# Kernel optimization log

Measured on AMD Instinct MI355X. Metric: run time of the kernel, lower is better.

Reference implementation:

```python
import jax
import jax.numpy as jnp
from jax import lax

D_MODEL = 2048
BATCH = 2
SEQ = 4096
DEPTH = 2

N_MIXERS = 2
ATT_HEADS = 16
ATT_HEAD_DIM = D_MODEL // ATT_HEADS
DILATED_PATTERNS = ((128, 1), (512, 4), (2048, 16))
ATT_BLOCK = 128
LSTM_HEADS = 4
LSTM_V_DIM = D_MODEL // LSTM_HEADS
LSTM_QK_DIM = LSTM_V_DIM // 2
LSTM_QK_WIDTH = LSTM_HEADS * LSTM_QK_DIM
LSTM_IN_WIDTH = 2 * LSTM_QK_WIDTH + 2 * D_MODEL + 2 * LSTM_HEADS
LSTM_CHUNK = 64
LSTM_CONV = 4
FFN_DIM = ((8 * D_MODEL // 3 + 255) // 256) * 256
FFN_CONV = 3
NORM_EPS = 1e-6


def rms_norm(x, g):
    xf = x.astype(jnp.float32)
    y = xf * lax.rsqrt(jnp.mean(xf * xf, axis=-1, keepdims=True) + NORM_EPS)
    return y * g.astype(jnp.float32)


def causal_dwconv(x, w, b):
    K = w.shape[0]
    S = x.shape[1]
    xp = jnp.pad(x, ((0, 0), (K - 1, 0), (0, 0)))
    y = b
    for j in range(K):
        y = y + w[j] * xp[:, j:j + S]
    return y


def dilated_branch(q, k, v, window, dil):
    B, H, S, hd = q.shape
    n_sub = -(-S // dil)
    nb = -(-n_sub // ATT_BLOCK)
    lp = nb * ATT_BLOCK
    pad = lp * dil - S

    def to_blocks(t):
        t = jnp.pad(t, ((0, 0), (0, 0), (0, pad), (0, 0)))
        t = t.reshape(B, H, lp, dil, hd).transpose(0, 1, 3, 2, 4)
        return t.reshape(B, H, dil, nb, ATT_BLOCK, hd)

    def with_prev(t):
        prev = jnp.pad(t[:, :, :, :-1], ((0, 0), (0, 0), (0, 0), (1, 0), (0, 0), (0, 0)))
        return jnp.concatenate([prev, t], axis=4)

    qb = to_blocks(q)
    kb = with_prev(to_blocks(k))
    vb = with_prev(to_blocks(v))
    s = jnp.einsum('bhrnid,bhrnjd->bhrnij', qb, kb)
    i = jnp.arange(ATT_BLOCK)[:, None]
    j = jnp.arange(2 * ATT_BLOCK)[None, :]
    dist = ATT_BLOCK + i - j
    band = (dist >= 0) & (dist <= window // dil)
    has_prev = (jnp.arange(nb) > 0)[:, None, None] | (j >= ATT_BLOCK)[None]
    valid = band[None] & has_prev
    s = jnp.where(valid, s, -jnp.inf)
    mx = jnp.max(s, axis=-1, keepdims=True)
    p = jnp.exp(s - mx)
    den = jnp.sum(p, axis=-1)
    o = jnp.einsum('bhrnij,bhrnjd->bhrnid', p, vb) / den[..., None]
    lse = mx[..., 0] + jnp.log(den)
    o = o.reshape(B, H, dil, lp, hd).transpose(0, 1, 3, 2, 4).reshape(B, H, lp * dil, hd)[:, :, :S]
    lse = lse.reshape(B, H, dil, lp).transpose(0, 1, 3, 2).reshape(B, H, lp * dil)[:, :, :S]
    return o, lse


def dilated_attention(x, norm_g, w_qkv, q_gain, k_gain, w_o):
    B, S, _ = x.shape
    h = rms_norm(x, norm_g).astype(x.dtype)
    z = (h @ w_qkv).reshape(B, S, 3, ATT_HEADS, ATT_HEAD_DIM)
    z = z.astype(jnp.float32).transpose(2, 0, 3, 1, 4)
    q = rms_norm(z[0], q_gain) * (ATT_HEAD_DIM ** -0.5)
    k = rms_norm(z[1], k_gain)
    v = z[2]
    outs = []
    lses = []
    for window, dil in DILATED_PATTERNS:
        o, l = dilated_branch(q, k, v, window, dil)
        outs.append(o)
        lses.append(l)
    wts = jax.nn.softmax(jnp.stack(lses), axis=0)
    o = jnp.einsum('gbhs,gbhsd->bshd', wts, jnp.stack(outs)).reshape(B, S, D_MODEL)
    return o.astype(x.dtype) @ w_o


def mlstm_mixer(x, norm_g, w_in, gate_bias, conv_w, conv_b, head_gain, w_out):
    B, S, _ = x.shape
    H, dk, dv, L = LSTM_HEADS, LSTM_QK_DIM, LSTM_V_DIM, LSTM_CHUNK
    QKW = LSTM_QK_WIDTH
    h = rms_norm(x, norm_g).astype(x.dtype)
    z = h @ w_in
    qk = jax.nn.silu(causal_dwconv(z[..., :2 * QKW], conv_w, conv_b)).astype(jnp.float32)
    q = qk[..., :QKW].reshape(B, S, H, dk).transpose(0, 2, 1, 3)
    k = qk[..., QKW:].reshape(B, S, H, dk).transpose(0, 2, 1, 3) * (dk ** -0.5)
    v = z[..., 2 * QKW:2 * QKW + D_MODEL].astype(jnp.float32).reshape(B, S, H, dv).transpose(0, 2, 1, 3)
    o_gate = jax.nn.sigmoid(z[..., 2 * QKW + D_MODEL:2 * QKW + 2 * D_MODEL].astype(jnp.float32))
    gates = (z[..., 2 * QKW + 2 * D_MODEL:].astype(jnp.float32) + gate_bias.astype(jnp.float32)).transpose(0, 2, 1)
    log_i = gates[:, :H]
    log_f = jax.nn.log_sigmoid(gates[:, H:])
    nc = S // L

    def chunks(t):
        return jnp.moveaxis(t.reshape((B, H, nc, L) + t.shape[3:]), 2, 0)

    causal = jnp.tril(jnp.ones((L, L), dtype=bool))

    def step(carry, inp):
        C, n, m = carry
        qc, kc, vc, lic, lfc = inp
        b = jnp.cumsum(lfc, axis=-1)
        D = jnp.where(causal, b[..., :, None] - b[..., None, :] + lic[..., None, :], -jnp.inf)
        g = b + m[..., None]
        m_t = jnp.maximum(g, jnp.max(D, axis=-1))
        P = jnp.exp(D - m_t[..., None])
        inter = jnp.exp(g - m_t)
        W = P * jnp.einsum('bhld,bhsd->bhls', qc, kc)
        num = inter[..., None] * jnp.einsum('bhld,bhde->bhle', qc, C) + jnp.einsum('bhls,bhse->bhle', W, vc)
        den = inter * jnp.einsum('bhld,bhd->bhl', qc, n) + jnp.sum(W, axis=-1)
        h_c = num / jnp.maximum(jnp.abs(den), jnp.exp(-m_t))[..., None]
        bL = b[..., -1]
        a = bL[..., None] - b + lic
        m_new = jnp.maximum(bL + m, jnp.max(a, axis=-1))
        decay = jnp.exp(bL + m - m_new)
        wts = jnp.exp(a - m_new[..., None])
        C_new = decay[..., None, None] * C + jnp.einsum('bhs,bhsd,bhse->bhde', wts, kc, vc)
        n_new = decay[..., None] * n + jnp.einsum('bhs,bhsd->bhd', wts, kc)
        return (C_new, n_new, m_new), h_c

    init = (jnp.zeros((B, H, dk, dv), jnp.float32), jnp.zeros((B, H, dk), jnp.float32), jnp.zeros((B, H), jnp.float32))
    _, hs = lax.scan(step, init, (chunks(q), chunks(k), chunks(v), chunks(log_i), chunks(log_f)))
    hs = jnp.moveaxis(hs, 0, 2).reshape(B, H, S, dv).transpose(0, 2, 1, 3)
    hs = rms_norm(hs, head_gain.reshape(H, dv)).reshape(B, S, D_MODEL) * o_gate
    return hs.astype(x.dtype) @ w_out


def conv_ffn(x, norm_g, w_up, conv_w, conv_b, w_down):
    h = rms_norm(x, norm_g).astype(x.dtype)
    u = causal_dwconv(h @ w_up, conv_w, conv_b)
    gate = u[..., :FFN_DIM]
    up = u[..., FFN_DIM:]
    return (jax.nn.silu(gate) * up) @ w_down


def setup_inputs(seed: int = 0) -> dict:
    key = jax.random.key(seed)
    ks = jax.random.split(key, 24)
    n_a = (DEPTH + 1) // 2
    n_b = DEPTH // 2
    res = (2 * DEPTH) ** -0.5
    f32 = jnp.float32

    def nrm(k, shape, scale):
        return scale * jax.random.normal(k, shape, f32)

    def gain(k, shape):
        return 1.0 + nrm(k, shape, 0.05)

    def conv_init(k, n, width, ch):
        ident = jnp.zeros((width, ch), f32).at[width - 1].set(1.0)
        return ident[None] + nrm(k, (n, width, ch), 0.3)

    x = jax.random.normal(ks[0], (BATCH, SEQ, D_MODEL), f32)
    lstm_gate_bias = jnp.concatenate([
        nrm(ks[8], (n_b, LSTM_HEADS), 0.1),
        jnp.linspace(3.0, 6.0, LSTM_HEADS, dtype=f32)[None] + nrm(ks[9], (n_b, LSTM_HEADS), 0.1)], axis=1)
    return {
        'x': x,
        'attn_norm': gain(ks[1], (n_a, D_MODEL)),
        'attn_w_qkv': nrm(ks[2], (n_a, D_MODEL, 3 * D_MODEL), D_MODEL ** -0.5),
        'attn_q_gain': gain(ks[3], (n_a, ATT_HEAD_DIM)),
        'attn_k_gain': gain(ks[4], (n_a, ATT_HEAD_DIM)),
        'attn_w_o': nrm(ks[5], (n_a, D_MODEL, D_MODEL), res * D_MODEL ** -0.5),
        'lstm_norm': gain(ks[6], (n_b, D_MODEL)),
        'lstm_w_in': nrm(ks[7], (n_b, D_MODEL, LSTM_IN_WIDTH), D_MODEL ** -0.5),
        'lstm_gate_bias': lstm_gate_bias,
        'lstm_conv_w': conv_init(ks[10], n_b, LSTM_CONV, 2 * LSTM_QK_WIDTH),
        'lstm_conv_b': nrm(ks[11], (n_b, 2 * LSTM_QK_WIDTH), 0.01),
        'lstm_head_gain': gain(ks[12], (n_b, D_MODEL)),
        'lstm_w_out': nrm(ks[13], (n_b, D_MODEL, D_MODEL), res * D_MODEL ** -0.5),
        'ffn_norm': gain(ks[14], (DEPTH, D_MODEL)),
        'ffn_w_up': nrm(ks[15], (DEPTH, D_MODEL, 2 * FFN_DIM), D_MODEL ** -0.5),
        'ffn_conv_w': conv_init(ks[16], DEPTH, FFN_CONV, 2 * FFN_DIM),
        'ffn_conv_b': nrm(ks[17], (DEPTH, 2 * FFN_DIM), 0.01),
        'ffn_w_down': nrm(ks[18], (DEPTH, FFN_DIM, D_MODEL), res * FFN_DIM ** -0.5),
    }


def reference(x, attn_norm, attn_w_qkv, attn_q_gain, attn_k_gain, attn_w_o,
              lstm_norm, lstm_w_in, lstm_gate_bias, lstm_conv_w, lstm_conv_b, lstm_head_gain, lstm_w_out,
              ffn_norm, ffn_w_up, ffn_conv_w, ffn_conv_b, ffn_w_down):
    for i in range(DEPTH):
        j = i // N_MIXERS
        if i % N_MIXERS == 0:
            x = x + dilated_attention(x, attn_norm[j], attn_w_qkv[j], attn_q_gain[j], attn_k_gain[j], attn_w_o[j])
        else:
            x = x + mlstm_mixer(x, lstm_norm[j], lstm_w_in[j], lstm_gate_bias[j], lstm_conv_w[j],
                                lstm_conv_b[j], lstm_head_gain[j], lstm_w_out[j])
        x = x + conv_ffn(x, ffn_norm[i], ffn_w_up[i], ffn_conv_w[i], ffn_conv_b[i], ffn_w_down[i])
    return x
```

## Files before the change

### kernel.hip

```cpp
#include <hip/hip_runtime.h>
#include <cstdio>
#include <cstdint>
#include <cstring>

namespace pg8 {
#define PG8_LAS __attribute__((address_space(3)))
typedef unsigned short bf16_t;
typedef short bf16x8 __attribute__((ext_vector_type(8)));
typedef float f32x4 __attribute__((ext_vector_type(4)));
typedef unsigned u32x4 __attribute__((ext_vector_type(4)));
constexpr int BM = 256, BK = 64, HALF = 128, HTB = HALF * BK * 2  , STAGE_BYTES = 8 * HTB, NXCD = 8, WGM = 8;

__host__ __device__ __forceinline__ int lds_byte(int r, int c) { const int st = (r >> 4) * 2 + (c >> 5), rr = r & 15, cc = c & 31, ob = rr * 64 + cc * 2; return st * 1024 + (ob ^ (((ob >> 9) & 1) << 5)); }
__host__ __device__ __forceinline__ void stage_rc(int b, int& R, int& C) { const int st = b / 1024, sb = b % 1024, swz = sb ^ (((sb >> 9) & 1) << 5); R = (st >> 1) * 16 + swz / 64; C = (st & 1) * 32 + (swz % 64) / 2; }
__host__ __device__ __forceinline__ int perm32(int rho) { const int n = rho >> 4, i = rho & 15; return 8 * (i >> 2) + 4 * n + (i & 3); }

struct Unit { int pm, pn; };
struct Gemm { const bf16_t* A; const bf16_t* Bt; int M, N, K; };

struct StaticOrder {
    int nM, nN, nwg, G, c;
    __host__ __device__ void init(int M, int N, int G_, int c_) { nM = M / BM; nN = N / BM; nwg = nM * nN; G = G_; c = c_; }
    __host__ __device__ void init_tiles(int nM_, int nN_, int G_, int c_) { nM = nM_; nN = nN_; nwg = nM * nN; G = G_; c = c_; }
    __host__ __device__ bool next(int i, Unit& u) const {
// ... 179 lines not shown
    static __host__ __device__ __forceinline__ int b_row0(int pn) { return (pn / TPS) * SEQL + (pn % TPS) * TSTRIDE - 2; }
    bf16_t* G; const float* cw; const float* cb; PG8_LAS float* xl;
    __device__ __forceinline__ void operator()(f32x4 (&acc)[2][2][4][2], const Unit& u, int wr, int wc, int fr, int fq, int ui) const {
        const int wid = wr * 4 + wc, lane = fq * 16 + fr, seq = u.pn / TPS, tbase = (u.pn % TPS) * TSTRIDE - 2;
        PG8_LAS unsigned* tails = (PG8_LAS unsigned*)xl; PG8_LAS unsigned short* ob = (PG8_LAS unsigned short*)(xl + 2048) + wid * 512; PG8_LAS float* coef = xl + 4096; const PG8_LAS float* rsl = xl + 5120 + 256 * ui;
#pragma unroll
        for (int bj = 0; bj < 2; ++bj) { const f32x4 r0 = *(const PG8_LAS f32x4*)(rsl + 128 * bj + 32 * wc + 8 * fq), r1 = *(const PG8_LAS f32x4*)(rsl + 128 * bj + 32 * wc + 8 * fq + 4);
#pragma unroll
            for (int ai = 0; ai < 2; ++ai)
#pragma unroll
                for (int m = 0; m < 4; ++m) { acc[ai][bj][m][0] = acc[ai][bj][m][0] * r0; acc[ai][bj][m][1] = acc[ai][bj][m][1] * r1; } }
        if (fq == 3) {
#pragma unroll
            for (int bj = 0; bj < 2; ++bj)
#pragma unroll
                for (int ai = 0; ai < 2; ++ai)
#pragma unroll
                    for (int m = 0; m < 4; ++m) tails[((wid * 2 + bj) * 8 + ai * 4 + m) * 16 + fr] = cvt_pk_bf16(acc[ai][bj][m][1][2], acc[ai][bj][m][1][3]);
        }
        { const int tid_ = threadIdx.x; if (tid_ < 256) { const int a_ = tid_ >> 5, c_ = tid_ & 31, up_ = a_ >> 2, j_ = a_ & 3;
            const float* src = (j_ < 3 ? cw + j_ * 2 * FF : cb) + up_ * FF + 128 * u.pm + 4 * c_;
            *(PG8_LAS f32x4*)(coef + a_ * 128 + 4 * c_) = *(const f32x4*)src; } }
        asm volatile("s_waitcnt lgkmcnt(0)" ::: "memory"); __builtin_amdgcn_s_barrier(); asm volatile("" ::: "memory");
#pragma unroll
        for (int bj = 0; bj < 2; ++bj) {
            const bool has_src = (wc > 0) || (bj == 1);
            const int swid = (wc > 0) ? wid - 1 : wr * 4 + 3, sbj = (wc > 0) ? bj : 0;
            const bool firstgrp = (tbase < 0) && (bj == 0) && (wc == 0) && (fq == 0);
#pragma unroll
            for (int mp = 0; mp < 2; ++mp) {
                unsigned pk[2][2][2];
#pragma unroll
                for (int mq = 0; mq < 2; ++mq) { const int m = 2 * mp + mq;
                    float cv[2][8];
#pragma unroll
                    for (int ai = 0; ai < 2; ++ai) {
                        float sq[8];
#pragma unroll
                        for (int j = 0; j < 8; ++j) sq[j] = acc[ai][bj][m][j >> 2][j & 3];
                        float p6 = __shfl_up(sq[6], 16), p7 = __shfl_up(sq[7], 16);
                        if (fq == 0) { unsigned tv = 0u; if (has_src) tv = tails[((swid * 2 + sbj) * 8 + ai * 4 + m) * 16 + fr];
                            p6 = __builtin_bit_cast(float, tv << 16); p7 = __builtin_bit_cast(float, tv & 0xffff0000u); }
                        if (firstgrp) { sq[0] = 0.f; sq[1] = 0.f; }
                        const PG8_LAS float* cf = coef + ai * 512 + 64 * wr + 16 * m + fr; const float w0 = cf[0], w1 = cf[128], w2 = cf[256], bb = cf[384];
                        cv[ai][0] = bb + w0 * p6 + w1 * p7 + w2 * sq[0];
                        cv[ai][1] = bb + w0 * p7 + w1 * sq[0] + w2 * sq[1];
#pragma unroll
                        for (int j = 2; j < 8; ++j) cv[ai][j] = bb + w0 * sq[j - 2] + w1 * sq[j - 1] + w2 * sq[j];
                    }
                    float o[8];
#pragma unroll
                    for (int j = 0; j < 8; ++j) o[j] = cv[0][j] * __builtin_amdgcn_rcpf(1.f + __expf(-cv[0][j])) * cv[1][j];
#pragma unroll
                    for (int n = 0; n < 2; ++n) { pk[mq][n][0] = cvt_pk_bf16(o[4 * n], o[4 * n + 1]); pk[mq][n][1] = cvt_pk_bf16(o[4 * n + 2], o[4 * n + 3]); }
                }
#pragma unroll
                for (int n = 0; n < 2; ++n) {
#pragma unroll
                    for (int mq = 0; mq < 2; ++mq) {
                        ob[(4 * fq + 0) * 32 + 16 * mq + fr] = (unsigned short)(pk[mq][n][0] & 0xffffu); ob[(4 * fq + 1) * 32 + 16 * mq + fr] = (unsigned short)(pk[mq][n][0] >> 16);
                        ob[(4 * fq + 2) * 32 + 16 * mq + fr] = (unsigned short)(pk[mq][n][1] & 0xffffu); ob[(4 * fq + 3) * 32 + 16 * mq + fr] = (unsigned short)(pk[mq][n][1] >> 16); }
                    asm volatile("s_waitcnt lgkmcnt(0)" ::: "memory");
                    { const int trow = lane >> 2, chunk = lane & 3; const u32x4 v = *(const PG8_LAS u32x4*)(ob + trow * 32 + chunk * 8);
                      const int tl = 128 * bj + 32 * wc + 8 * (trow >> 2) + 4 * n + (trow & 3), t = tbase + tl;
                      asm volatile("s_waitcnt lgkmcnt(0)" ::: "memory");
                      if (tl >= 2 && tl < 2 + TSTRIDE && t < SEQL) *(u32x4*)(G + (size_t)(seq * SEQL + t) * FF + 128 * u.pm + 64 * wr + 32 * mp + 8 * chunk) = v; }
                }
            }
        }
    }
};
template <class Epi, class Sched, bool ALIGN_EPI = false, bool SP2 = false>
__device__ __forceinline__ void gemm_phase(PG8_LAS unsigned char* lds, const Gemm g, const Sched& S, const Epi& E) {
    const int tid = threadIdx.x, wid = __builtin_amdgcn_readfirstlane(tid >> 6), lane = tid & 63, wr = wid >> 2, wc = wid & 3, fr = lane & 15, fq = lane >> 4;
    const int K = g.K, nt = K / BK;
    unsigned voffA[2], voffB[2];
#pragma unroll
    for (int i = 0; i < 2; ++i) { int R, C; stage_rc(tid * 16 + i * 8192, R, C); const int Rb = Epi::PERM ? ((R & ~31) + perm32(R & 31)) : R;
        voffA[i] = (unsigned)(R * K + C) * 2u; voffB[i] = (unsigned)(Rb * K + C) * 2u; }
    const size_t kstep = (size_t)(BK * 2);
    const size_t hstep = (size_t)HALF * K * 2;
    const size_t tstep = 2 * hstep;
    const unsigned ldsw = (unsigned)wid * 1024u;
    const int aoff = lds_byte(wr * 64 + fr, fq * 8), boff = lds_byte(wc * 32 + fr, fq * 8);
#define PG8_SA(b, h) (((b) * 2 + (h)) * HTB)
// ... 236 lines not shown
        if (old + 1u == (gen + 1u) * nloc) {
            __builtin_amdgcn_fence(__ATOMIC_RELEASE, "agent");
            asm volatile("s_waitcnt vmcnt(0)" ::: "memory");
            const unsigned og = xb_add(&bar[XB_TOP], 1u);
            const unsigned tg = og / nx;
            if (og + 1u == (tg + 1u) * nx) xb_add(&bar[XB_TOPGEN], 1u);
            else XB_SPIN(xb_ld(&bar[XB_TOPGEN]) == tg, bar);
            __builtin_amdgcn_fence(__ATOMIC_ACQUIRE, "agent");
            xb_add(&bar[XB_XGEN(b.x)], 1u);
            asm volatile("s_waitcnt vmcnt(0)" ::: "memory");
        } else {
            XB_SPIN(xb_ld(&bar[XB_XGEN(b.x)]) == gen, bar);
            __builtin_amdgcn_fence(__ATOMIC_ACQUIRE, "agent");
            asm volatile("s_waitcnt vmcnt(0)" ::: "memory");
        }
    }
    __syncthreads();
}


constexpr int NWAVES = 8, NTHREADS = 512;
constexpr int RING_BYTES = 131072;
constexpr int MISC_OFF = 163840 - 256;
constexpr int LDS_BYTES = 163840;
constexpr int CW_BAR = 4096;
constexpr size_t CTL_ZERO_BYTES = 64 * 1024;

struct Args { const float* in[18]; float* out; unsigned char* ws; int ph_lo, ph_hi; };

struct Frame {
    LAS unsigned char* lds; int tid, lane, wave, vcu, G;
};

__device__ __forceinline__ void p_convert(const Frame& F, const float* W, bf16* WT, int K, int ldn, int N, bool gate_perm = false, int rank = 0, int nranks = 0, const float* kgain = nullptr) {
    LAS float* scr = (LAS float*)(F.lds + F.wave * 16384);
    if (nranks == 0) { nranks = F.G; rank = F.vcu; }
    if (rank < 0 || rank >= nranks) return;
    const int gw = rank * NWAVES + F.wave, NGW = nranks * NWAVES;
    const int nblk = N / 32, items = (K / 64) * nblk;
    const LAS float* kgl = nullptr;
    if (kgain) { LAS float* gl = (LAS float*)(F.lds + NWAVES * 16384); __syncthreads();
        for (int i = F.tid; i < K / 4; i += NTHREADS) *(LAS f32x4*)(gl + 4 * i) = *(const f32x4*)(kgain + 4 * i);
        __syncthreads(); kgl = gl; }
    f32x4 cur[8], nxt[8];
    if (gw < items) transpose_load(W, ldn, nblk, gw, F.lane, nxt);
    for (int it = gw; it < items; it += NGW) {
#pragma unroll
        for (int i = 0; i < 8; ++i) cur[i] = nxt[i];
        if (it + NGW < items) transpose_load(W, ldn, nblk, it + NGW, F.lane, nxt);
        transpose_store(cur, K, nblk, WT, scr, it, F.lane, gate_perm, kgl);
    }
}

__device__ __forceinline__ void p_pack_gates(const Frame& F, const float* w_in, float* gwt) {
    for (int id = F.vcu * NTHREADS + F.tid; id < DM * 2; id += F.G * NTHREADS) { const int k = id >> 1, hf = id & 1; *(f32x4*)(gwt + k * 8 + hf * 4) = *(const f32x4*)(w_in + (size_t)k * INW + INW_MAIN + hf * 4); }
}
template <bool XBF> __device__ __forceinline__ int nrm_idx(int q, int lane) { return XBF ? 2 * (64 * (q >> 1) + lane) + (q & 1) : 64 * q + lane; }
template <bool XBF> __device__ __forceinline__ f32x4 nrm_ld(const void* x, size_t row, int q, int lane) {
    if constexpr (XBF) { const v2u w = ((const v2u*)((const bf16*)x + row * DM))[nrm_idx<XBF>(q, lane)]; return (f32x4){bflo(w.x), bfhi(w.x), bflo(w.y), bfhi(w.y)}; }
    else return ((const f32x4*)((const float*)x + row * DM))[nrm_idx<XBF>(q, lane)];
}
template <bool XBF> __device__ __forceinline__ void p_rmsnorm(const Frame& F, const void* x, const float* g, bf16* hn, const float* w_in, const float* gate_bias, float* gates) {
    const int gw = F.vcu * NWAVES + F.wave, NGW = F.G * NWAVES, lane = F.lane;
    LAS float* gwl = (LAS float*)F.lds;
    if (w_in) { __syncthreads();
#pragma unroll
        for (int i = 0; i < 8; ++i) { const int id = F.tid + NTHREADS * i, k = id >> 1; *(LAS f32x4*)(gwl + (k >> 3) * 68 + (k & 7) * 8 + (id & 1) * 4) = *(const f32x4*)(w_in + id * 4); }
        __syncthreads(); }
    f32x4 gg[8], nx[8];
#pragma unroll
    for (int j = 0; j < 8; ++j) gg[j] = ((const f32x4*)g)[nrm_idx<XBF>(j, lane)];
// ... 91 lines not shown
    const float* gb = gates + (size_t)(b * SEQ + t0) * 8;
    float lf[8], li[8];
#pragma unroll
    for (int i = 0; i < 8; ++i) { lf[i] = gb[i * 8 + 4 + h]; li[i] = gb[i * 8 + h]; }
    float s = 0.f;
#pragma unroll
    for (int i = 0; i < 8; ++i) { lf[i] = log_sigmoidf_(lf[i]); s += lf[i]; }
    float inc = s;
#pragma unroll
    for (int o = 1; o < 64; o <<= 1) { const float y = __shfl_up(inc, o); if (lane >= o) inc += y; }
    __syncthreads();
    if (lane == 63) wsum[w] = inc;
    __syncthreads();
    float base = 0.f;
#pragma unroll
    for (int q = 0; q < 8; ++q) base += (q < w) ? wsum[q] : 0.f;
    float Fc = base + inc - s, lm = -INFINITY; float u[8], Fv[8];
#pragma unroll
    for (int i = 0; i < 8; ++i) { Fc += lf[i]; Fv[i] = Fc; u[i] = li[i] - Fc; lm = fmaxf(lm, u[i]); }
    float pm = lm;
#pragma unroll
    for (int o = 1; o < 64; o <<= 1) { const float y = __shfl_up(pm, o); if (lane >= o) pm = fmaxf(pm, y); }
    if (lane == 63) wmax[w] = pm;
    __syncthreads();
    float mm = __shfl_up(pm, 1); if (lane == 0) mm = 0.f;
#pragma unroll
    for (int q = 0; q < 8; ++q) mm = fmaxf(mm, (q < w) ? wmax[q] : 0.f);
    mm = fmaxf(mm, 0.f);
#pragma unroll
    for (int i = 0; i < 8; ++i) { mm = fmaxf(mm, u[i]); U[bh * SEQ + t0 + i] = u[i]; Mx[bh * SEQ + t0 + i] = mm; E[bh * SEQ + t0 + i] = __expf(-(Fv[i] + mm)); }
    __syncthreads();
}

constexpr int S2_KSTR = 320, S2_KBUF = 64 * S2_KSTR;
constexpr int S2_VSTR = 192, S2_VBUF = 64 * S2_VSTR;
constexpr int S2_NWG = 128;
__device__ __forceinline__ void p_lstm_state(const Frame& F, const bf16* qk, const bf16* z, const float* U, const float* Mx, unsigned char* cst, float* nst) {
    const int item = F.vcu; if (item >= S2_NWG) return;
    const int bh = item >> 4, dkh = (item >> 3) & 1, dvp = item & 7, b = bh >> 2, h = bh & 3;
    const int tid = F.tid, lane = F.lane, w = F.wave, hi = lane >> 5, g1 = (lane >> 4) & 1, q4 = (lane & 15) >> 2, p4 = lane & 3, kbk = w & 3, vbk = w >> 2;
    LAS unsigned char* kb0 = F.lds; LAS unsigned char* vb0 = F.lds + 2 * S2_KBUF;
    const size_t rbase = (size_t)b * SEQ;
    const bf16* kg = qk + rbase * DM + QKW + h * LDK + 128 * dkh;
    const bf16* vg = z + rbase * INW_MAIN + 2 * QKW + h * LDV + 64 * dvp;
    const float* Ub = U + bh * SEQ; const float* Mb = Mx + bh * SEQ;
    const bool donorm = (dvp == 0);
    f32x16 acc;
#pragma unroll
    for (int r = 0; r < 16; ++r) acc[r] = 0.f;
    v4u kreg[4][2]; v4u vreg[4];
    LAS float* wtl = (LAS float*)(F.lds + 2 * S2_KBUF + 2 * S2_VBUF); LAS float* decl = wtl + SEQ; LAS float* nl = decl + 64;
    __syncthreads();
#pragma unroll
    for (int i = 0; i < 8; ++i) { const int t = tid + 512 * i; wtl[t] = __expf(Ub[t] - Mb[(t & ~63) + 63]); }
    if (tid < 64) decl[tid] = __expf((tid > 0 ? Mb[tid * 64 - 1] : 0.f) - Mb[tid * 64 + 63]);
    const int krow = tid >> 4, kch = tid & 15, vrow = tid >> 3, vch = tid & 7, nd = tid & 127, ntq = tid >> 7;
    float nacc = 0.f;
#define L2_LOAD(c, sl) do { const int t0_ = (c) * 64; \
        _Pragma("unroll") for (int i_ = 0; i_ < 2; ++i_) kreg[sl][i_] = *(const v4u*)(kg + (size_t)(t0_ + krow + 32 * i_) * DM + kch * 8); \
        vreg[sl] = *(const v4u*)(vg + (size_t)(t0_ + vrow) * INW_MAIN + vch * 8); } while (0)
#define L2_STORE(sl, buf, c_) do { \
        _Pragma("unroll") for (int i_ = 0; i_ < 2; ++i_) *(LAS v4u*)(kb0 + (buf) * S2_KBUF + (krow + 32 * i_) * S2_KSTR + kch * 16) = kreg[sl][i_]; \
        { const float wt_ = wtl[(c_) * 64 + vrow]; v4u o_; const v4u vr_ = vreg[sl]; \
            o_.x = pk2(bflo(vr_.x) * wt_, bfhi(vr_.x) * wt_); o_.y = pk2(bflo(vr_.y) * wt_, bfhi(vr_.y) * wt_); o_.z = pk2(bflo(vr_.z) * wt_, bfhi(vr_.z) * wt_); o_.w = pk2(bflo(vr_.w) * wt_, bfhi(vr_.w) * wt_); \
            *(LAS v4u*)(vb0 + (buf) * S2_VBUF + vrow * S2_VSTR + vch * 16) = o_; } } while (0)
    const int koff = (8 * hi + q4) * S2_KSTR + (32 * kbk + 16 * g1 + 4 * p4) * 2;
    const int voff = (8 * hi + q4) * S2_VSTR + (32 * vbk + 16 * g1 + 4 * p4) * 2;
    unsigned char* cdst = cst + ((size_t)(bh * 64) * NSL + (2 * dvp + vbk)) * CST_SLICE + ((size_t)((4 * dkh + kbk) * 2) * 64 + lane) * 16;
    float* ndst = nst + (size_t)(bh * 64) * LDK + 128 * dkh + nd;
    __syncthreads();
    L2_LOAD(0, 0); L2_LOAD(1, 1); L2_LOAD(2, 2); L2_LOAD(3, 3);
    L2_STORE(0, 0, 0);
    __syncthreads();
#define L2_CSTORE(c_) do { unsigned char* d = cdst + (size_t)(c_) * NSL * CST_SLICE; \
          _Pragma("unroll") for (int s_ = 0; s_ < 2; ++s_) { v4u o; o.x = pk2(acc[8 * s_ + 0], acc[8 * s_ + 1]); o.y = pk2(acc[8 * s_ + 2], acc[8 * s_ + 3]); o.z = pk2(acc[8 * s_ + 4], acc[8 * s_ + 5]); o.w = pk2(acc[8 * s_ + 6], acc[8 * s_ + 7]); \
              *(v4u*)(d + s_ * 1024) = o; } } while (0)
#define L2_ITER(c, sl, sln) do { \
        const float decay = decl[c]; \
        if (donorm) { nl[(((c) & 1) * 4 + ntq) * 128 + nd] = nacc; \
            if ((c) > 0 && tid < 128) { const LAS float* np_ = nl + ((((c) - 1) & 1) * 4) * 128 + tid; ndst[(size_t)((c) - 1) * LDK] = (np_[0] + np_[128]) + (np_[256] + np_[384]); } \
            float np = 0.f; const LAS unsigned char* kr_ = kb0 + ((c) & 1) * S2_KBUF + (16 * ntq) * S2_KSTR + nd * 2; const LAS float* wr_ = wtl + (c) * 64 + 16 * ntq; \
            _Pragma("unroll") for (int t_ = 0; t_ < 16; ++t_) np += wr_[t_] * bf2f(*(const LAS unsigned short*)(kr_ + t_ * S2_KSTR)); \
            nacc = nacc * decay + np; } \
        _Pragma("unroll") for (int r = 0; r < 16; ++r) acc[r] *= decay; \
        { lds_cptr kp = (lds_cptr)(kb0 + ((c) & 1) * S2_KBUF + koff); lds_cptr vp = (lds_cptr)(vb0 + ((c) & 1) * S2_VBUF + voff); \
          _Pragma("unroll") for (int ks = 0; ks < 4; ++ks) { \
              const bf16x8 a = cat8(vtr(kp + ks * 16 * S2_KSTR), vtr(kp + ks * 16 * S2_KSTR + 4 * S2_KSTR)); \
              const bf16x8 bb = cat8(vtr(vp + ks * 16 * S2_VSTR), vtr(vp + ks * 16 * S2_VSTR + 4 * S2_VSTR)); \
              acc = __builtin_amdgcn_mfma_f32_32x32x16_bf16(a, bb, acc, 0, 0, 0); } } \
        if ((c) + 1 < 64) { L2_STORE(sln, ((c) + 1) & 1, (c) + 1); } \
        if ((c) + 4 < 64) L2_LOAD((c) + 4, sl); \
        if ((c) + 1 < 64) L2_CSTORE((c) + 1);            \
        asm volatile("s_waitcnt lgkmcnt(0)" ::: "memory"); __builtin_amdgcn_s_barrier(); asm volatile("" ::: "memory"); } while (0)
    L2_CSTORE(0);
    for (int c4 = 0; c4 < 64; c4 += 4) { L2_ITER(c4, 0, 1); L2_ITER(c4 + 1, 1, 2); L2_ITER(c4 + 2, 2, 3); L2_ITER(c4 + 3, 3, 0); }
    if (donorm && tid < 128) { const LAS float* np_ = nl + 4 * 128 + tid; ndst[(size_t)63 * LDK] = (np_[0] + np_[128]) + (np_[256] + np_[384]); }
#undef L2_ITER
#undef L2_CSTORE
#undef L2_LOAD
#undef L2_STORE
}

constexpr int L3_QSTR = 528, L3_VSTR = 1088, L3_WSTR = 144;
constexpr int L3_Q = 0, L3_K = L3_Q + 64 * L3_QSTR, L3_V = L3_K + 64 * L3_QSTR, L3_W = L3_V + 64 * L3_VSTR, L3_SC = L3_W + 64 * L3_WSTR, L3_END = L3_SC + 8192;
__device__ __forceinline__ void p_lstm_out(const Frame& F, const bf16* qk, const bf16* z, const float* U, const float* Mx, const float* E, const unsigned char* cst, const float* nst, const float* hgain, bf16* O) {
    const int tid = F.tid, lane = F.lane, w = F.wave, hi = lane >> 5, g1 = (lane >> 4) & 1, q4 = (lane & 15) >> 2, p4 = lane & 3, l31 = lane & 31;
    LAS unsigned char* lds = F.lds;
    LAS float* sc = (LAS float*)(lds + L3_SC);
    LAS float* uS = sc, *Mrow = sc + 64, *inter = sc + 128, *Erow = sc + 192, *dinv = sc + 256, *nvec = sc + 320, *ssq = sc + 576, *rstdv = sc + 1088;
    for (int item = F.vcu; item < 8 * 64; item += F.G) {
        const int bh = item >> 6, c = item & 63, b = bh >> 2, h = bh & 3, t0 = c * 64;
        const size_t row0 = (size_t)b * SEQ + t0;
        __syncthreads();
        { v4u rq[4], rk[4], rv[8];
#pragma unroll
          for (int i = 0; i < 4; ++i) { const int id = tid + 512 * i, r = id >> 5, ch = id & 31;
              rq[i] = *(const v4u*)(qk + (row0 + r) * DM + h * LDK + ch * 8); rk[i] = *(const v4u*)(qk + (row0 + r) * DM + QKW + h * LDK + ch * 8); }
#pragma unroll
          for (int i = 0; i < 8; ++i) { const int id = tid + 512 * i, r = id >> 6, ch = id & 63; rv[i] = *(const v4u*)(z + (row0 + r) * INW_MAIN + 2 * QKW + h * LDV + ch * 8); }
#pragma unroll
          for (int i = 0; i < 4; ++i) { const int id = tid + 512 * i, r = id >> 5, ch = id & 31;
              *(LAS v4u*)(lds + L3_Q + r * L3_QSTR + ch * 16) = rq[i]; *(LAS v4u*)(lds + L3_K + r * L3_QSTR + ch * 16) = rk[i]; }
#pragma unroll
          for (int i = 0; i < 8; ++i) { const int id = tid + 512 * i, r = id >> 6, ch = id & 63; *(LAS v4u*)(lds + L3_V + r * L3_VSTR + ch * 16) = rv[i]; } }
        if (tid < 64) { const float mr = Mx[bh * SEQ + t0 + tid]; const float mp = (c > 0) ? Mx[bh * SEQ + t0 - 1] : 0.f;
            uS[tid] = U[bh * SEQ + t0 + tid]; Mrow[tid] = mr; inter[tid] = __expf(mp - mr); Erow[tid] = E[bh * SEQ + t0 + tid]; }
        else if (tid < 128) { const int i4 = tid - 64; *(LAS f32x4*)(nvec + 4 * i4) = *(const f32x4*)(nst + (size_t)(bh * 64 + c) * LDK + 4 * i4); }
        __syncthreads();
        { const int rt = w >> 1, i15 = lane & 15, quad = lane >> 4;
#pragma unroll
          for (int cc = 0; cc < 2; ++cc) { const int ct = 2 * (w & 1) + cc;
// ... 255 lines not shown
    F.tid = threadIdx.x; F.lane = F.tid & 63; F.wave = __builtin_amdgcn_readfirstlane(F.tid >> 6);
    F.G = gridDim.x; { const int bx = blockIdx.x; F.vcu = (F.G % 8 == 0) ? (bx % 8) * (F.G / 8) + bx / 8 : bx; }
    volatile LAS unsigned* MISC = (volatile LAS unsigned*)(F.lds + MISC_OFF);
    static_assert(L3_END <= MISC_OFF, "LDS map");
    for (int u = F.tid; u < (LDS_BYTES - MISC_OFF) / 4; u += NTHREADS) ((LAS unsigned*)(F.lds + MISC_OFF))[u] = 0u;
    __syncthreads();
    unsigned char* ws = args.ws;
    unsigned* ctl = (unsigned*)(ws + WS_CTL);
    XcdBarrier bar = xcd_barrier_post(ctl + CW_BAR, MISC);

    const float* x = args.in[0];
    const float *attn_norm = args.in[1], *w_qkv = args.in[2], *q_gain = args.in[3], *k_gain = args.in[4], *w_o = args.in[5];
    const float *lstm_norm = args.in[6], *w_in = args.in[7], *gate_bias = args.in[8], *lconv_w = args.in[9], *lconv_b = args.in[10], *head_gain = args.in[11], *w_out = args.in[12];
    const float *ffn_norm = args.in[13], *w_up = args.in[14], *fconv_w = args.in[15], *fconv_b = args.in[16], *w_down = args.in[17];
    float* out = args.out;
    bf16 *Wqkv = (bf16*)(ws + WS_WQKV), *Wo = (bf16*)(ws + WS_WO), *Win = (bf16*)(ws + WS_WIN), *Wout = (bf16*)(ws + WS_WOUT), *Wup = (bf16*)(ws + WS_WUP), *Wdn = (bf16*)(ws + WS_WDN);
    bf16 *HN = (bf16*)(ws + WS_HN), *G = (bf16*)(ws + WS_G), *QKV = (bf16*)(ws + WS_QKV), *O = (bf16*)(ws + WS_O), *QKC = (bf16*)(ws + WS_QKC), *U = (bf16*)(ws + WS_U);
    bf16* OG = (bf16*)(ws + WS_QKC); float* LSE = (float*)(ws + WS_G);
    float* SSQ = (float*)(ws + WS_SSQ); float* GWT = (float*)(ws + WS_GWT); bf16* XR = (bf16*)(ws + WS_XR);
    float *GATES = (float*)(ws + WS_GATES), *SU = (float*)(ws + WS_SU), *SM = (float*)(ws + WS_SM), *SE = (float*)(ws + WS_SE);

    const int lo = args.ph_lo, hi = args.ph_hi;
#define IN(k) (lo <= (k) && (k) < hi)

    int ph = 0;
#ifndef PROBE_MASK
#define PROBE_MASK 0u
#endif
#define PHASE(body) do { if (IN(ph)) { body; if ((PROBE_MASK >> ph) & 1u) { body; } } if (IN(ph) && IN(ph + 1)) xcd_barrier(bar); ++ph; } while (0)
    PHASE(
        p_convert(F, w_qkv, Wqkv, DM, NQKV, NQKV);
        p_convert(F, w_o, Wo, DM, DM, DM);
        p_convert(F, w_in, Win, DM, INW, INW_MAIN);
        p_convert(F, w_up, Wup, DM, FFN2, FFN2, true, 0, 0, ffn_norm);
        p_convert(F, w_down, Wdn, FFN, DM, DM);
        p_pack_gates(F, w_in, GWT);
        p_rmsnorm<false>(F, x, attn_norm, HN, nullptr, nullptr, nullptr));
    PHASE(p_gemm_qkv(F, HN, Wqkv, q_gain, k_gain, QKV));
    PHASE(p_attn(F, QKV, q_gain, k_gain, OG, LSE));
    PHASE(p_attn_combine(F, OG, LSE, O));
    PHASE((p_gemm_res<false, true, true>(F, O, Wo, DM, DM, x, XR, SSQ)));
    PHASE(p_gemm_convgate(F, XR, Wup, fconv_w, fconv_b, G, SSQ));
    PHASE((p_gemm_res<true, true, false>(F, G, Wdn, DM, FFN, XR, XR)));
    PHASE(p_rmsnorm<true>(F, XR, lstm_norm, HN, GWT, gate_bias, GATES));
    PHASE(p_gemm_bf16(F, HN, Win, INW_MAIN, DM, QKV));
    PHASE(p_lstm_scan2(F, GATES, SU, SM, SE); p_lstm_conv(F, QKV, lconv_w, lconv_b, QKC));
    PHASE(p_lstm_state(F, QKC, QKV, SU, SM, ws + WS_CST, (float*)(ws + WS_NST));
          p_convert(F, w_up + (size_t)DM * FFN2, Wup + (size_t)FFN2 * DM, DM, FFN2, FFN2, true, F.vcu - S2_NWG, F.G - S2_NWG, ffn_norm + DM);
          p_convert(F, w_down + (size_t)FFN * DM, Wdn + (size_t)DM * FFN, FFN, DM, DM, false, F.vcu - S2_NWG, F.G - S2_NWG);
          p_convert(F, w_out, Wout, DM, DM, DM, false, F.vcu - S2_NWG, F.G - S2_NWG));
    PHASE(p_lstm_out(F, QKC, QKV, SU, SM, SE, ws + WS_CST, (const float*)(ws + WS_NST), head_gain, O));
    PHASE((p_gemm_res<true, true, true>(F, O, Wout, DM, DM, XR, XR, SSQ)));
    PHASE(p_gemm_convgate(F, XR, Wup + (size_t)FFN2 * DM, fconv_w + 3 * FFN2, fconv_b + FFN2, G, SSQ));
    PHASE((p_gemm_res<true, false, false>(F, G, Wdn + (size_t)DM * FFN, DM, FFN, XR, out)));
#undef PHASE
#undef IN
}

extern "C" void kernel_launch(void* const* d_in, const int* in_sizes, int n_in, void* d_out, int out_size, void* d_ws, size_t ws_size, hipStream_t stream) {
    static int grid = 0;
    if (grid == 0) {
        if (n_in != 18 || in_sizes[0] != MROWS * DM || out_size != MROWS * DM || ws_size < WS_END) { fprintf(stderr, "kernel_launch: unexpected problem (n_in %d, ws %zu < %zu)\n", n_in, ws_size, (size_t)WS_END); grid = -1; return; }
        int dev = 0, cus = 0, per_cu = 0;
        if (hipGetDevice(&dev) != hipSuccess || hipDeviceGetAttribute(&cus, hipDeviceAttributeMultiprocessorCount, dev) != hipSuccess) { grid = -1; return; }
        if (hipFuncSetAttribute((const void*)mega, hipFuncAttributeMaxDynamicSharedMemorySize, LDS_BYTES) != hipSuccess) { fprintf(stderr, "kernel_launch: hipFuncSetAttribute failed\n"); grid = -1; return; }
        if (hipOccupancyMaxActiveBlocksPerMultiprocessor(&per_cu, (const void*)mega, NTHREADS, LDS_BYTES) != hipSuccess || per_cu < 1) { fprintf(stderr, "kernel_launch: occupancy query says %d\n", per_cu); per_cu = 1; }
        (void)hipGetLastError();
        grid = cus;
    }
    if (grid < 0) return;
    if (hipMemsetAsync((char*)d_ws + WS_CTL, 0, CTL_ZERO_BYTES, stream) != hipSuccess) return;
    Args a; memset(&a, 0, sizeof(a));
    for (int i = 0; i < 18; ++i) a.in[i] = (const float*)d_in[i];
    a.out = (float*)d_out; a.ws = (unsigned char*)d_ws; a.ph_lo = 0; a.ph_hi = N_PHASES;
    void* kargs[] = {&a};
    hipError_t e = hipLaunchCooperativeKernel((const void*)mega, dim3(grid), dim3(NTHREADS), kargs, LDS_BYTES, stream);
    if (e != hipSuccess) { fprintf(stderr, "kernel_launch: cooperative launch failed: %s; plain launch instead\n", hipGetErrorString(e)); (void)hipGetLastError();
        hipLaunchKernelGGL(mega, dim3(grid), dim3(NTHREADS), LDS_BYTES, stream, a); }
}
```

Baseline: 1.831 ms.

## Repartition mLSTM state kernel, vectorize conv-gate epilogue, move Wout conversion earlier

The mLSTM chunk-state phase switches from 128 workgroups split over key-halves and value-slices to 8*NSL workgroups, each covering the full key width for one 32-wide value slice. The normalizer state is now computed by an extra slice whose V values are set to ones, instead of a separate scalar loop. The conv-gate epilogue is rewritten with packed float2 math and exp2-based sigmoid to cut VALU instruction count. The Wout weight conversion moves into the first phase, and p_convert's rank parameters are reinterpreted as an offset range. This trades extra MFMA work on the ones-slice for a shorter serial normalizer path and a changed workgroup count.

```diff
diff --git a/kernel.hip b/kernel.hip
--- a/kernel.hip
+++ b/kernel.hip
@@ -235,25 +235,29 @@
                 unsigned pk[2][2][2];
 #pragma unroll
                 for (int mq = 0; mq < 2; ++mq) { const int m = 2 * mp + mq;
-                    float cv[2][8];
+                    f32x2 cv[2][4];
 #pragma unroll
                     for (int ai = 0; ai < 2; ++ai) {
-                        float sq[8];
-#pragma unroll
-                        for (int j = 0; j < 8; ++j) sq[j] = acc[ai][bj][m][j >> 2][j & 3];
-                        float p6 = __shfl_up(sq[6], 16), p7 = __shfl_up(sq[7], 16);
+                        f32x2 P[5];
+#pragma unroll
+                        for (int k = 0; k < 4; ++k) P[k + 1] = (f32x2){acc[ai][bj][m][k >> 1][2 * (k & 1)], acc[ai][bj][m][k >> 1][2 * (k & 1) + 1]};
+                        float p6 = __shfl_up(P[4].x, 16), p7 = __shfl_up(P[4].y, 16);
                         if (fq == 0) { unsigned tv = 0u; if (has_src) tv = tails[((swid * 2 + sbj) * 8 + ai * 4 + m) * 16 + fr];
                             p6 = __builtin_bit_cast(float, tv << 16); p7 = __builtin_bit_cast(float, tv & 0xffff0000u); }
-                        if (firstgrp) { sq[0] = 0.f; sq[1] = 0.f; }
+                        if (firstgrp) P[1] = (f32x2){0.f, 0.f};
+                        P[0] = (f32x2){p6, p7};
                         const PG8_LAS float* cf = coef + ai * 512 + 64 * wr + 16 * m + fr; const float w0 = cf[0], w1 = cf[128], w2 = cf[256], bb = cf[384];
-                        cv[ai][0] = bb + w0 * p6 + w1 * p7 + w2 * sq[0];
-                        cv[ai][1] = bb + w0 * p7 + w1 * sq[0] + w2 * sq[1];
-#pragma unroll
-                        for (int j = 2; j < 8; ++j) cv[ai][j] = bb + w0 * sq[j - 2] + w1 * sq[j - 1] + w2 * sq[j];
+                        const f32x2 W0 = {w0, w0}, W1 = {w1, w1}, W2 = {w2, w2}, BB = {bb, bb};
+#pragma unroll
+                        for (int k = 0; k < 4; ++k) { const f32x2 Q = {P[k].y, P[k + 1].x};
+                            cv[ai][k] = W2 * P[k + 1] + (W1 * Q + (W0 * P[k] + BB)); }
                     }
                     float o[8];
 #pragma unroll
-                    for (int j = 0; j < 8; ++j) o[j] = cv[0][j] * __builtin_amdgcn_rcpf(1.f + __expf(-cv[0][j])) * cv[1][j];
+                    for (int k = 0; k < 4; ++k) { const f32x2 t = cv[0][k] * (f32x2){-1.4426950408889634f, -1.4426950408889634f};
+                        const f32x2 d = (f32x2){__builtin_amdgcn_exp2f(t.x), __builtin_amdgcn_exp2f(t.y)} + (f32x2){1.f, 1.f};
+                        const f32x2 r = {__builtin_amdgcn_rcpf(d.x), __builtin_amdgcn_rcpf(d.y)};
+                        const f32x2 ov = cv[0][k] * r * cv[1][k]; o[2 * k] = ov.x; o[2 * k + 1] = ov.y; }
 #pragma unroll
                     for (int n = 0; n < 2; ++n) { pk[mq][n][0] = cvt_pk_bf16(o[4 * n], o[4 * n + 1]); pk[mq][n][1] = cvt_pk_bf16(o[4 * n + 2], o[4 * n + 3]); }
                 }
@@ -556,11 +560,11 @@
     LAS unsigned char* lds; int tid, lane, wave, vcu, G;
 };
 
-__device__ __forceinline__ void p_convert(const Frame& F, const float* W, bf16* WT, int K, int ldn, int N, bool gate_perm = false, int rank = 0, int nranks = 0, const float* kgain = nullptr) {
+__device__ __forceinline__ void p_convert(const Frame& F, const float* W, bf16* WT, int K, int ldn, int N, bool gate_perm = false, int rank0 = 0, int nranks = 0, const float* kgain = nullptr) {
     LAS float* scr = (LAS float*)(F.lds + F.wave * 16384);
-    if (nranks == 0) { nranks = F.G; rank = F.vcu; }
-    if (rank < 0 || rank >= nranks) return;
-    const int gw = rank * NWAVES + F.wave, NGW = nranks * NWAVES;
+    if (nranks == 0) nranks = F.G;
+    if (F.vcu < rank0 || F.vcu >= rank0 + nranks) return;
+    const int gw = (F.vcu - rank0) * NWAVES + F.wave, NGW = nranks * NWAVES;
     const int nblk = N / 32, items = (K / 64) * nblk;
     const LAS float* kgl = nullptr;
     if (kgain) { LAS float* gl = (LAS float*)(F.lds + NWAVES * 16384); __syncthreads();
@@ -718,71 +722,62 @@
     __syncthreads();
 }
 
-constexpr int S2_KSTR = 320, S2_KBUF = 64 * S2_KSTR;
-constexpr int S2_VSTR = 192, S2_VBUF = 64 * S2_VSTR;
-constexpr int S2_NWG = 128;
 __device__ __forceinline__ void p_lstm_state(const Frame& F, const bf16* qk, const bf16* z, const float* U, const float* Mx, unsigned char* cst, float* nst) {
-    const int item = F.vcu; if (item >= S2_NWG) return;
-    const int bh = item >> 4, dkh = (item >> 3) & 1, dvp = item & 7, b = bh >> 2, h = bh & 3;
-    const int tid = F.tid, lane = F.lane, w = F.wave, hi = lane >> 5, g1 = (lane >> 4) & 1, q4 = (lane & 15) >> 2, p4 = lane & 3, kbk = w & 3, vbk = w >> 2;
-    LAS unsigned char* kb0 = F.lds; LAS unsigned char* vb0 = F.lds + 2 * S2_KBUF;
+    const int item = F.vcu; if (item >= 8 * NSL) return;
+    const int bh = item / NSL, j = item % NSL, b = bh >> 2, h = bh & 3;
+    const int tid = F.tid, lane = F.lane, w = F.wave, hi = lane >> 5, g1 = (lane >> 4) & 1, q4 = (lane & 15) >> 2, p4 = lane & 3;
+    LAS unsigned char* kb0 = F.lds; LAS unsigned char* vb0 = F.lds + 2 * L2_KBUF;
     const size_t rbase = (size_t)b * SEQ;
-    const bf16* kg = qk + rbase * DM + QKW + h * LDK + 128 * dkh;
-    const bf16* vg = z + rbase * INW_MAIN + 2 * QKW + h * LDV + 64 * dvp;
+    const bf16* kg = qk + rbase * DM + QKW + h * LDK;
+    const bf16* vg = z + rbase * INW_MAIN + 2 * QKW + h * LDV + 32 * j;
     const float* Ub = U + bh * SEQ; const float* Mb = Mx + bh * SEQ;
-    const bool donorm = (dvp == 0);
+    const bool ones = (j == NSL - 1);
     f32x16 acc;
 #pragma unroll
     for (int r = 0; r < 16; ++r) acc[r] = 0.f;
-    v4u kreg[4][2]; v4u vreg[4];
-    LAS float* wtl = (LAS float*)(F.lds + 2 * S2_KBUF + 2 * S2_VBUF); LAS float* decl = wtl + SEQ; LAS float* nl = decl + 64;
+    v4u kreg[4][4]; v4u vreg[4];
+#pragma unroll
+    for (int q = 0; q < 4; ++q) vreg[q] = (v4u){0u, 0u, 0u, 0u};
+    LAS float* wtl = (LAS float*)(F.lds + 2 * L2_KBUF + 2 * L2_VBUF); LAS float* decl = wtl + SEQ;
     __syncthreads();
 #pragma unroll
     for (int i = 0; i < 8; ++i) { const int t = tid + 512 * i; wtl[t] = __expf(Ub[t] - Mb[(t & ~63) + 63]); }
     if (tid < 64) decl[tid] = __expf((tid > 0 ? Mb[tid * 64 - 1] : 0.f) - Mb[tid * 64 + 63]);
-    const int krow = tid >> 4, kch = tid & 15, vrow = tid >> 3, vch = tid & 7, nd = tid & 127, ntq = tid >> 7;
-    float nacc = 0.f;
+    const int vrow = tid >> 2, vch = tid & 3;
 #define L2_LOAD(c, sl) do { const int t0_ = (c) * 64; \
-        _Pragma("unroll") for (int i_ = 0; i_ < 2; ++i_) kreg[sl][i_] = *(const v4u*)(kg + (size_t)(t0_ + krow + 32 * i_) * DM + kch * 8); \
-        vreg[sl] = *(const v4u*)(vg + (size_t)(t0_ + vrow) * INW_MAIN + vch * 8); } while (0)
+        _Pragma("unroll") for (int i_ = 0; i_ < 4; ++i_) { const int id_ = tid + 512 * i_, row_ = id_ >> 5, ch_ = id_ & 31; kreg[sl][i_] = *(const v4u*)(kg + (size_t)(t0_ + row_) * DM + ch_ * 8); } \
+        if (tid < 256 && !ones) vreg[sl] = *(const v4u*)(vg + (size_t)(t0_ + vrow) * INW_MAIN + vch * 8); } while (0)
 #define L2_STORE(sl, buf, c_) do { \
-        _Pragma("unroll") for (int i_ = 0; i_ < 2; ++i_) *(LAS v4u*)(kb0 + (buf) * S2_KBUF + (krow + 32 * i_) * S2_KSTR + kch * 16) = kreg[sl][i_]; \
-        { const float wt_ = wtl[(c_) * 64 + vrow]; v4u o_; const v4u vr_ = vreg[sl]; \
-            o_.x = pk2(bflo(vr_.x) * wt_, bfhi(vr_.x) * wt_); o_.y = pk2(bflo(vr_.y) * wt_, bfhi(vr_.y) * wt_); o_.z = pk2(bflo(vr_.z) * wt_, bfhi(vr_.z) * wt_); o_.w = pk2(bflo(vr_.w) * wt_, bfhi(vr_.w) * wt_); \
-            *(LAS v4u*)(vb0 + (buf) * S2_VBUF + vrow * S2_VSTR + vch * 16) = o_; } } while (0)
-    const int koff = (8 * hi + q4) * S2_KSTR + (32 * kbk + 16 * g1 + 4 * p4) * 2;
-    const int voff = (8 * hi + q4) * S2_VSTR + (32 * vbk + 16 * g1 + 4 * p4) * 2;
-    unsigned char* cdst = cst + ((size_t)(bh * 64) * NSL + (2 * dvp + vbk)) * CST_SLICE + ((size_t)((4 * dkh + kbk) * 2) * 64 + lane) * 16;
-    float* ndst = nst + (size_t)(bh * 64) * LDK + 128 * dkh + nd;
+        _Pragma("unroll") for (int i_ = 0; i_ < 4; ++i_) { const int id_ = tid + 512 * i_, row_ = id_ >> 5, ch_ = id_ & 31; *(LAS v4u*)(kb0 + (buf) * L2_KBUF + row_ * L2_KSTR + ch_ * 16) = kreg[sl][i_]; } \
+        if (tid < 256) { const float wt_ = wtl[(c_) * 64 + vrow]; v4u o_; const v4u vr_ = vreg[sl]; \
+            if (ones) { const unsigned pw_ = pk2(wt_, wt_); o_ = (v4u){pw_, pw_, pw_, pw_}; } \
+            else { o_.x = pk2(bflo(vr_.x) * wt_, bfhi(vr_.x) * wt_); o_.y = pk2(bflo(vr_.y) * wt_, bfhi(vr_.y) * wt_); o_.z = pk2(bflo(vr_.z) * wt_, bfhi(vr_.z) * wt_); o_.w = pk2(bflo(vr_.w) * wt_, bfhi(vr_.w) * wt_); } \
+            *(LAS v4u*)(vb0 + (buf) * L2_VBUF + vrow * 64 + vch * 16) = o_; } } while (0)
+    const int koff = (8 * hi + q4) * L2_KSTR + (32 * w + 16 * g1 + 4 * p4) * 2;
+    const int voff = (8 * hi + q4) * 64 + (16 * g1 + 4 * p4) * 2;
+    unsigned char* cdst = cst + ((size_t)(bh * 64) * NSL + j) * CST_SLICE + ((size_t)(w * 2) * 64 + lane) * 16;
     __syncthreads();
     L2_LOAD(0, 0); L2_LOAD(1, 1); L2_LOAD(2, 2); L2_LOAD(3, 3);
     L2_STORE(0, 0, 0);
     __syncthreads();
-#define L2_CSTORE(c_) do { unsigned char* d = cdst + (size_t)(c_) * NSL * CST_SLICE; \
+#define L2_ITER(c, sl, sln) do { \
+        { unsigned char* d = cdst + (size_t)(c) * NSL * CST_SLICE; \
           _Pragma("unroll") for (int s_ = 0; s_ < 2; ++s_) { v4u o; o.x = pk2(acc[8 * s_ + 0], acc[8 * s_ + 1]); o.y = pk2(acc[8 * s_ + 2], acc[8 * s_ + 3]); o.z = pk2(acc[8 * s_ + 4], acc[8 * s_ + 5]); o.w = pk2(acc[8 * s_ + 6], acc[8 * s_ + 7]); \
-              *(v4u*)(d + s_ * 1024) = o; } } while (0)
-#define L2_ITER(c, sl, sln) do { \
+              *(v4u*)(d + s_ * 1024) = o; } \
+          if (ones && (lane & 31) == 0) { float* nd = nst + (size_t)(bh * 64 + (c)) * LDK + 32 * w + 4 * hi; \
+              _Pragma("unroll") for (int r = 0; r < 16; ++r) nd[(r & 3) + 8 * (r >> 2)] = acc[r]; } } \
         const float decay = decl[c]; \
-        if (donorm) { nl[(((c) & 1) * 4 + ntq) * 128 + nd] = nacc; \
-            if ((c) > 0 && tid < 128) { const LAS float* np_ = nl + ((((c) - 1) & 1) * 4) * 128 + tid; ndst[(size_t)((c) - 1) * LDK] = (np_[0] + np_[128]) + (np_[256] + np_[384]); } \
-            float np = 0.f; const LAS unsigned char* kr_ = kb0 + ((c) & 1) * S2_KBUF + (16 * ntq) * S2_KSTR + nd * 2; const LAS float* wr_ = wtl + (c) * 64 + 16 * ntq; \
-            _Pragma("unroll") for (int t_ = 0; t_ < 16; ++t_) np += wr_[t_] * bf2f(*(const LAS unsigned short*)(kr_ + t_ * S2_KSTR)); \
-            nacc = nacc * decay + np; } \
         _Pragma("unroll") for (int r = 0; r < 16; ++r) acc[r] *= decay; \
-        { lds_cptr kp = (lds_cptr)(kb0 + ((c) & 1) * S2_KBUF + koff); lds_cptr vp = (lds_cptr)(vb0 + ((c) & 1) * S2_VBUF + voff); \
+        { lds_cptr kp = (lds_cptr)(kb0 + ((c) & 1) * L2_KBUF + koff); lds_cptr vp = (lds_cptr)(vb0 + ((c) & 1) * L2_VBUF + voff); \
           _Pragma("unroll") for (int ks = 0; ks < 4; ++ks) { \
-              const bf16x8 a = cat8(vtr(kp + ks * 16 * S2_KSTR), vtr(kp + ks * 16 * S2_KSTR + 4 * S2_KSTR)); \
-              const bf16x8 bb = cat8(vtr(vp + ks * 16 * S2_VSTR), vtr(vp + ks * 16 * S2_VSTR + 4 * S2_VSTR)); \
+              const bf16x8 a = cat8(vtr(kp + ks * 16 * L2_KSTR), vtr(kp + ks * 16 * L2_KSTR + 4 * L2_KSTR)); \
+              const bf16x8 bb = cat8(vtr(vp + ks * 16 * 64), vtr(vp + ks * 16 * 64 + 4 * 64)); \
               acc = __builtin_amdgcn_mfma_f32_32x32x16_bf16(a, bb, acc, 0, 0, 0); } } \
         if ((c) + 1 < 64) { L2_STORE(sln, ((c) + 1) & 1, (c) + 1); } \
         if ((c) + 4 < 64) L2_LOAD((c) + 4, sl); \
-        if ((c) + 1 < 64) L2_CSTORE((c) + 1);            \
         asm volatile("s_waitcnt lgkmcnt(0)" ::: "memory"); __builtin_amdgcn_s_barrier(); asm volatile("" ::: "memory"); } while (0)
-    L2_CSTORE(0);
     for (int c4 = 0; c4 < 64; c4 += 4) { L2_ITER(c4, 0, 1); L2_ITER(c4 + 1, 1, 2); L2_ITER(c4 + 2, 2, 3); L2_ITER(c4 + 3, 3, 0); }
-    if (donorm && tid < 128) { const LAS float* np_ = nl + 4 * 128 + tid; ndst[(size_t)63 * LDK] = (np_[0] + np_[128]) + (np_[256] + np_[384]); }
 #undef L2_ITER
-#undef L2_CSTORE
 #undef L2_LOAD
 #undef L2_STORE
 }
@@ -1104,6 +1099,7 @@
         p_convert(F, w_qkv, Wqkv, DM, NQKV, NQKV);
         p_convert(F, w_o, Wo, DM, DM, DM);
         p_convert(F, w_in, Win, DM, INW, INW_MAIN);
+        p_convert(F, w_out, Wout, DM, DM, DM);
         p_convert(F, w_up, Wup, DM, FFN2, FFN2, true, 0, 0, ffn_norm);
         p_convert(F, w_down, Wdn, FFN, DM, DM);
         p_pack_gates(F, w_in, GWT);
@@ -1118,9 +1114,8 @@
     PHASE(p_gemm_bf16(F, HN, Win, INW_MAIN, DM, QKV));
     PHASE(p_lstm_scan2(F, GATES, SU, SM, SE); p_lstm_conv(F, QKV, lconv_w, lconv_b, QKC));
     PHASE(p_lstm_state(F, QKC, QKV, SU, SM, ws + WS_CST, (float*)(ws + WS_NST));
-          p_convert(F, w_up + (size_t)DM * FFN2, Wup + (size_t)FFN2 * DM, DM, FFN2, FFN2, true, F.vcu - S2_NWG, F.G - S2_NWG, ffn_norm + DM);
-          p_convert(F, w_down + (size_t)FFN * DM, Wdn + (size_t)DM * FFN, FFN, DM, DM, false, F.vcu - S2_NWG, F.G - S2_NWG);
-          p_convert(F, w_out, Wout, DM, DM, DM, false, F.vcu - S2_NWG, F.G - S2_NWG));
+          p_convert(F, w_up + (size_t)DM * FFN2, Wup + (size_t)FFN2 * DM, DM, FFN2, FFN2, true, 8 * NSL, F.G - 8 * NSL, ffn_norm + DM);
+          p_convert(F, w_down + (size_t)FFN * DM, Wdn + (size_t)DM * FFN, FFN, DM, DM, false, 8 * NSL, F.G - 8 * NSL));
     PHASE(p_lstm_out(F, QKC, QKV, SU, SM, SE, ws + WS_CST, (const float*)(ws + WS_NST), head_gain, O));
     PHASE((p_gemm_res<true, true, true>(F, O, Wout, DM, DM, XR, XR, SSQ)));
     PHASE(p_gemm_convgate(F, XR, Wup + (size_t)FFN2 * DM, fconv_w + 3 * FFN2, fconv_b + FFN2, G, SSQ));
```

Measured after the change: 1.831 ms. About the same (-0.0%).
